# Kernel optimization log

Hardware: AMD Instinct MI355X
Metric: run time of the kernel (lower is better)

Reference implementation:

```python
import jax, jax.numpy as jnp
from jax import lax
import numpy as np

D_MODEL = 1024
BATCH = 8
SEQ = 8192
DEPTH = 4
DEC_BATCH = 32
DEC_SEQ = 64
PAST_LEN = 2048

CHUNK = 64
HEAD_DIM = 64
A_HEADS = 4
A_BAND_CHUNKS = 8
A_REL_MAX = 128
A_REL_SIZE = (CHUNK - 1) + A_REL_MAX + 1
MLA_HEADS = 4
MLA_Q_RANK = 256
MLA_KV_RANK = 256
MLA_NOPE = 128
MLA_ROPE = 64
MLA_V = 128
SB_HEADS = 4
Q_BLOCK = 128
K_BLOCK = 128
Q_GROUPS = 8
BIG_POS = 2 ** 30
D_FF = 4 * D_MODEL
ROPE_THETA = 10000.0
EPS = 1e-6
NEG = -1e30
A_W = A_HEADS * HEAD_DIM
MLA_W = MLA_HEADS * MLA_V
SB_W = SB_HEADS * HEAD_DIM
MIX_W = A_W + MLA_W + SB_W
IN_COLS = 3 * A_W + MLA_Q_RANK + MLA_KV_RANK + MLA_ROPE + 3 * SB_W


def rmsnorm(x, g):
    xf = x.astype(jnp.float32)
    y = xf * lax.rsqrt(jnp.mean(xf * xf, axis=-1, keepdims=True) + EPS)
    return (y * g.astype(jnp.float32)).astype(x.dtype)


def rope(x, pos):
    half = x.shape[-1] // 2
    inv = ROPE_THETA ** (-jnp.arange(half, dtype=jnp.float32) / half)
    ang = pos.astype(jnp.float32)[:, None] * inv[None, :]
    shape = (1, pos.shape[0]) + (1,) * (x.ndim - 3) + (half,)
    cos, sin = jnp.cos(ang).reshape(shape), jnp.sin(ang).reshape(shape)
    x1, x2 = x[..., :half], x[..., half:]
    return jnp.concatenate([x1 * cos - x2 * sin, x1 * sin + x2 * cos], axis=-1).astype(x.dtype)


def _split_proj(h, pos, w_in, g_cq, g_ckv):
    B, S, _ = h.shape
    sizes = [A_W, A_W, A_W, MLA_Q_RANK, MLA_KV_RANK, MLA_ROPE, SB_W, SB_W, SB_W]
    cuts = [int(c) for c in np.cumsum(sizes)[:-1]]
    p = jnp.einsum('bsd,de->bse', h, w_in)
    qa, ka, va, cq, ckv, kr, qc, kc, vc = jnp.split(p, cuts, axis=-1)
    hd = lambda t: t.reshape(B, S, -1, HEAD_DIM)
    return (hd(qa), hd(ka), hd(va), rmsnorm(cq, g_cq), rmsnorm(ckv, g_ckv), rope(kr, pos),
            hd(qc), hd(kc), hd(vc))


def _rel_bias(rel, dist):
    idx = jnp.clip(dist, -(CHUNK - 1), A_REL_MAX) + (CHUNK - 1)
    return rel[:, idx].astype(jnp.float32)


def _band_prompt(q, k, v, rel):
    B, S, H, d = q.shape
    nc = S // CHUNK
    nb = A_BAND_CHUNKS + 1
    blk = lambda t: t.reshape(B, nc, CHUNK, H, d)

    def band(t):
        tp = jnp.pad(blk(t), ((0, 0), (A_BAND_CHUNKS, 0), (0, 0), (0, 0), (0, 0)))
        return jnp.concatenate([tp[:, i:i + nc] for i in range(nb)], axis=2)

    kb, vb = band(k), band(v)
    kpos = jnp.arange(nb * CHUNK)
    dist = A_BAND_CHUNKS * CHUNK + jnp.arange(CHUNK)[:, None] - kpos[None, :]
    bias = _rel_bias(rel, dist)
    valid = (jnp.arange(nc)[:, None] + kpos[None, :] // CHUNK) >= A_BAND_CHUNKS
    s = jnp.einsum('bcqhd,bckhd->bchqk', blk(q), kb).astype(jnp.float32) * HEAD_DIM ** -0.5 + bias[None, None]
    s = jnp.where(valid[None, :, None, None, :], s, NEG)
    p = jax.nn.softmax(s, axis=-1).astype(v.dtype)
    return jnp.einsum('bchqk,bckhd->bcqhd', p, vb).reshape(B, S, H, d)


def _band_sample(q, k, v, rel, n_cached):
    T, K = q.shape[1], k.shape[1]
    dist = (n_cached + jnp.arange(T))[:, None] - jnp.arange(K)[None, :]
    s = jnp.einsum('bqhd,bkhd->bhqk', q, k).astype(jnp.float32) * HEAD_DIM ** -0.5 + _rel_bias(rel, dist)[None]
    p = jax.nn.softmax(s, axis=-1).astype(v.dtype)
    return jnp.einsum('bhqk,bkhd->bqhd', p, v)


def _mla_q(cq, pos, w_uq):
    q = jnp.einsum('bsr,rhe->bshe', cq, w_uq)
    return q[..., :MLA_NOPE], rope(q[..., MLA_NOPE:], pos)


def _mla_kv(ckv, w_ukv):
    kv = jnp.einsum('bsr,rhe->bshe', ckv, w_ukv)
    return kv[..., :MLA_NOPE], kv[..., MLA_NOPE:]


def _mla_core(qn, qp, qpos, kn, kp, v, kpos):
    s = (jnp.einsum('bqhe,bkhe->bhqk', qn, kn).astype(jnp.float32)
         + jnp.einsum('bqhr,bkr->bhqk', qp, kp).astype(jnp.float32)) * (MLA_NOPE + MLA_ROPE) ** -0.5
    vis = (kpos[None, :] // CHUNK) <= (qpos[:, None] // CHUNK)
    s = jnp.where(vis, s, NEG)
    p = jax.nn.softmax(s, axis=-1).astype(v.dtype)
    return jnp.einsum('bhqk,bkhe->bqhe', p, v)


def _sb_core(q, qpos, k, v, kpos):
    B, K, H, d = k.shape
    pad = (-K) % K_BLOCK
    k = jnp.pad(k, ((0, 0), (0, pad), (0, 0), (0, 0)))
    v = jnp.pad(v, ((0, 0), (0, pad), (0, 0), (0, 0)))
    kpos = jnp.pad(kpos, (0, pad), constant_values=BIG_POS)
    nk = (K + pad) // K_BLOCK
    kb = k.reshape(B, nk, K_BLOCK, H, d)
    vb = v.reshape(B, nk, K_BLOCK, H, d)
    z = jnp.einsum('bqhd,bnjhd->bhqnj', q, kb).astype(jnp.float32) * HEAD_DIM ** -0.5
    causal = kpos.reshape(nk, K_BLOCK)[None] < qpos[:, None, None]
    l = jnp.where(causal, jax.nn.log_sigmoid(-z), 0.0)
    idx = jnp.arange(K_BLOCK)
    tri = (idx[:, None] >= idx[None, :]).astype(jnp.float32)
    inner = jnp.einsum('bhqnj,jk->bhqnk', l, tri)
    bidx = jnp.arange(nk)
    later = jnp.einsum('bhqm,mn->bhqn', inner[..., 0],
                       (bidx[:, None] > bidx[None, :]).astype(jnp.float32))
    a = jnp.where(causal, jnp.exp(jnp.minimum(z + inner + later[..., None], 0.0)), 0.0)
    return jnp.einsum('bhqnj,bnjhd->bqhd', a.astype(v.dtype), vb)


def _causal_sweep(core, qs, qpos, kvs, kpos):
    S = qpos.shape[0]
    nb = S // Q_BLOCK
    ng = min(Q_GROUPS, nb)
    bounds = [(i * nb) // ng for i in range(ng + 1)]
    outs = []
    for g0, g1 in zip(bounds[:-1], bounds[1:]):
        q0, q1, n = g0 * Q_BLOCK, g1 * Q_BLOCK, g1 - g0
        ks = tuple(t[:, :q1] for t in kvs)
        kp = kpos[:q1]
        blk = lambda t: jnp.moveaxis(t[:, q0:q1].reshape((t.shape[0], n, Q_BLOCK) + t.shape[2:]), 1, 0)
        xs = tuple(blk(t) for t in qs) + (qpos[q0:q1].reshape(n, Q_BLOCK),)
        out = lax.map(lambda a: core(*a[:-1], a[-1], *ks, kp), xs)
        out = jnp.moveaxis(out, 0, 1)
        outs.append(out.reshape((out.shape[0], n * Q_BLOCK) + out.shape[3:]))
    return jnp.concatenate(outs, axis=1)


def _merge(oa, om, osb, g_oa, g_om, g_os, w_out):
    B, S = oa.shape[:2]
    cat = jnp.concatenate([rmsnorm(oa.reshape(B, S, A_W), g_oa),
                           rmsnorm(om.reshape(B, S, MLA_W), g_om),
                           rmsnorm(osb.reshape(B, S, SB_W), g_os)], axis=-1)
    return jnp.einsum('bse,ed->bsd', cat, w_out)


def _ffn(h, w_up, w_down):
    u = jax.nn.relu(jnp.einsum('bsd,df->bsf', h, w_up))
    return jnp.einsum('bsf,fd->bsd', u * u, w_down)


def _mix_prompt(h, pos, w_in, g_cq, g_ckv, w_uq, w_ukv, a_rel, g_oa, g_om, g_os, w_out):
    S = h.shape[1]
    qa, ka, va, cq, ckv, kr, qc, kc, vc = _split_proj(h, pos, w_in, g_cq, g_ckv)
    oa = _band_prompt(qa, ka, va, a_rel)
    qn, qp = _mla_q(cq, pos, w_uq)
    kn, vm = _mla_kv(ckv, w_ukv)
    om = _causal_sweep(_mla_core, (qn, qp), pos, (kn, kr, vm), pos)
    osb = _causal_sweep(_sb_core, (qc,), pos, (kc, vc), pos)
    y = _merge(oa, om, osb, g_oa, g_om, g_os, w_out)
    lc = min(A_BAND_CHUNKS * CHUNK, S)
    return y, (ka[:, -lc:], va[:, -lc:], ckv, kr, kc, vc)


def _mix_sample(h, c_ak, c_av, c_ckv, c_kr, c_sk, c_sv,
                w_in, g_cq, g_ckv, w_uq, w_ukv, a_rel, g_oa, g_om, g_os, w_out):
    T = h.shape[1]
    n_past = c_ckv.shape[1]
    n_band = c_ak.shape[1]
    pos = n_past + jnp.arange(T)
    kpos = jnp.arange(n_past + T)
    qa, ka, va, cq, ckv, kr, qc, kc, vc = _split_proj(h, pos, w_in, g_cq, g_ckv)
    k_band = jnp.concatenate([c_ak, ka], axis=1)
    v_band = jnp.concatenate([c_av, va], axis=1)
    oa = _band_sample(qa, k_band, v_band, a_rel, n_band)
    qn, qp = _mla_q(cq, pos, w_uq)
    kn, vm = _mla_kv(jnp.concatenate([c_ckv, ckv], axis=1), w_ukv)
    om = _mla_core(qn, qp, pos, kn, jnp.concatenate([c_kr, kr], axis=1), vm, kpos)
    osb = _sb_core(qc, pos, jnp.concatenate([c_sk, kc], axis=1), jnp.concatenate([c_sv, vc], axis=1), kpos)
    y = _merge(oa, om, osb, g_oa, g_om, g_os, w_out)
    return y, (k_band[:, -n_band:], v_band[:, -n_band:], ckv, kr, kc, vc)


def setup_inputs(seed: int = 0) -> dict:
    key = jax.random.key(seed)
    ks = jax.random.split(key, 26)
    f32 = jnp.float32
    nrm = lambda k, shape, scale: jax.random.normal(k, shape, f32) * scale
    gain = lambda k, shape: 1.0 + 0.02 * jax.random.normal(k, shape, f32)
    la = min(A_BAND_CHUNKS * CHUNK, PAST_LEN)
    return {
        "x_prompt": nrm(ks[0], (BATCH, SEQ, D_MODEL), 1.0),
        "x_sample": nrm(ks[1], (DEC_BATCH, DEC_SEQ, D_MODEL), 1.0),
        "cache_a_k": nrm(ks[2], (DEPTH, DEC_BATCH, la, A_HEADS, HEAD_DIM), 1.0),
        "cache_a_v": nrm(ks[3], (DEPTH, DEC_BATCH, la, A_HEADS, HEAD_DIM), 1.0),
        "cache_mla_ckv": nrm(ks[4], (DEPTH, DEC_BATCH, PAST_LEN, MLA_KV_RANK), 1.0),
        "cache_mla_krope": nrm(ks[5], (DEPTH, DEC_BATCH, PAST_LEN, MLA_ROPE), 1.0),
        "cache_sb_k": nrm(ks[6], (DEPTH, DEC_BATCH, PAST_LEN, SB_HEADS, HEAD_DIM), 1.0),
        "cache_sb_v": nrm(ks[7], (DEPTH, DEC_BATCH, PAST_LEN, SB_HEADS, HEAD_DIM), 1.0),
        "g_mix": gain(ks[8], (DEPTH, D_MODEL)),
        "w_in": nrm(ks[9], (DEPTH, D_MODEL, IN_COLS), D_MODEL ** -0.5),
        "g_cq": gain(ks[10], (DEPTH, MLA_Q_RANK)),
        "g_ckv": gain(ks[11], (DEPTH, MLA_KV_RANK)),
        "w_uq": nrm(ks[12], (DEPTH, MLA_Q_RANK, MLA_HEADS, MLA_NOPE + MLA_ROPE), MLA_Q_RANK ** -0.5),
        "w_ukv": nrm(ks[13], (DEPTH, MLA_KV_RANK, MLA_HEADS, MLA_NOPE + MLA_V), MLA_KV_RANK ** -0.5),
        "a_rel_bias": nrm(ks[14], (DEPTH, A_HEADS, A_REL_SIZE), 0.5),
        "g_out_a": gain(ks[15], (DEPTH, A_W)),
        "g_out_mla": gain(ks[16], (DEPTH, MLA_W)),
        "g_out_sb": gain(ks[17], (DEPTH, SB_W)),
        "w_out": nrm(ks[18], (DEPTH, MIX_W, D_MODEL), (2.0 * MIX_W) ** -0.5),
        "g_ffn": gain(ks[19], (DEPTH, D_MODEL)),
        "w_up": nrm(ks[20], (DEPTH, D_MODEL, D_FF), D_MODEL ** -0.5),
        "w_down": nrm(ks[21], (DEPTH, D_FF, D_MODEL), (2.0 * D_FF) ** -0.5),
        "g_final": gain(ks[22], (D_MODEL,)),
    }


def reference(x_prompt, x_sample, cache_a_k, cache_a_v, cache_mla_ckv, cache_mla_krope, cache_sb_k, cache_sb_v,
              g_mix, w_in, g_cq, g_ckv, w_uq, w_ukv, a_rel_bias, g_out_a, g_out_mla, g_out_sb, w_out,
              g_ffn, w_up, w_down, g_final):
    xp, xs = x_prompt, x_sample
# ... rest of the reference not shown
```

## Files before the change

kernel.hip:

```cpp
#include <hip/hip_runtime.h>
#include <cstdio>
#include <cstdint>
namespace pg8 {
#define PG8_LAS __attribute__((address_space(3)))
typedef unsigned short bf16_t;
typedef short bf16x8 __attribute__((ext_vector_type(8)));
typedef float f32x4 __attribute__((ext_vector_type(4)));
typedef unsigned u32x4 __attribute__((ext_vector_type(4)));
constexpr int BM = 256, BK = 64, HALF = 128, HTB = HALF * BK * 2  , STAGE_BYTES = 8 * HTB, NXCD = 8, WGM = 8;

__host__ __device__ __forceinline__ int lds_byte(int r, int c) { const int st = (r >> 4) * 2 + (c >> 5), rr = r & 15, cc = c & 31, ob = rr * 64 + cc * 2; return st * 1024 + (ob ^ (((ob >> 9) & 1) << 5)); }
__host__ __device__ __forceinline__ void stage_rc(int b, int& R, int& C) { const int st = b / 1024, sb = b % 1024, swz = sb ^ (((sb >> 9) & 1) << 5); R = (st >> 1) * 16 + swz / 64; C = (st & 1) * 32 + (swz % 64) / 2; }
__host__ __device__ __forceinline__ int perm32(int rho) { const int n = rho >> 4, i = rho & 15; return 8 * (i >> 2) + 4 * n + (i & 3); }

struct Unit { int pm, pn; };
struct Gemm { const bf16_t* A; const bf16_t* Bt; int M, N, K; };

struct StaticOrder {
    int nM, nN, nwg, G, c;
    __host__ __device__ void init(int M, int N, int G_, int c_) { nM = M / BM; nN = N / BM; nwg = nM * nN; G = G_; c = c_; }
    __host__ __device__ bool next(int i, Unit& u) const {
        const long L = (long)i * G + c; if (L >= nwg) return false;
        int wgid = (int)L; { const int q = nwg / NXCD, r = nwg % NXCD, xcd = wgid % NXCD, off = wgid / NXCD; wgid = (xcd < r ? xcd * (q + 1) : r * (q + 1) + (xcd - r) * q) + off; }
        const int nig = WGM * nN, gid = wgid / nig, fm = gid * WGM, gsz = (nM - fm) < WGM ? (nM - fm) : WGM;
// ... 389 lines not shown
                        const unsigned tb = (unsigned)WS_ROPE + (unsigned)(row_pos(row) * 32 + 16 * wc + 4 * fq) * 8u;
                        const f32x4 c01 = LD16F(ws, tb), c23 = LD16F(ws, tb + 16);
                        const f32x4 x1 = acc[ai][0][m][0] * s, x2 = acc[ai][0][m][1] * s;
                        const f32x4 o1 = {x1.x * c01.x - x2.x * c01.y, x1.y * c01.z - x2.y * c01.w, x1.z * c23.x - x2.z * c23.y, x1.w * c23.z - x2.w * c23.w};
                        const f32x4 o2 = {x1.x * c01.y + x2.x * c01.x, x1.y * c01.w + x2.y * c01.z, x1.z * c23.y + x2.z * c23.x, x1.w * c23.w + x2.w * c23.z};
                        const unsigned ro = (unsigned)WS_KR + (unsigned)(row * 64 + 32 * wc + 4 * fq) * 2u; ST8(ws, ro, pk4(o1)); ST8(ws, ro + 32, pk4(o2));
                        bool hasf; const unsigned fo = out_row_boff(3, l, row, hasf) + (unsigned)(16 * wc + 4 * fq) * 4u;
                        ST16F(out, fo, o1); ST16F(out, fo + 128, o2);
                        asm volatile("" ::: "memory"); }
            }
        }
    }
};

struct EpiQup {
    static constexpr bool PERM = false, AFTER_DRAIN = false;
    unsigned char* ws;
    __device__ __forceinline__ void operator()(const f32x4 (&acc)[2][2][4][2], const pg8::Unit& u, int wr, int wc, int fr, int fq) const {
        const int row0 = u.pm * 256 + wr * 64 + fr;
        const int c00 = u.pn * 256 + wc * 32, e00 = c00 % 192, c01_ = c00 + 128, e01 = c01_ % 192;
#pragma unroll
        for (int ai = 0; ai < 2; ++ai)
#pragma unroll
            for (int m = 0; m < 4; ++m) { const int row = row0 + ai * 128 + m * 16; const unsigned ro = (unsigned)WS_QM + (unsigned)(row * 768 + 4 * fq) * 2u; const int pos = row_pos(row);
#pragma unroll
                for (int bj = 0; bj < 2; ++bj) { const int c0 = bj ? c01_ : c00, e0 = bj ? e01 : e00;
                    if (e0 >= 128) {
                        const unsigned tb = (unsigned)WS_ROPE + (unsigned)(pos * 32 + 16 * ((e0 - 128) >> 5) + 4 * fq) * 8u;
                        const f32x4 c01 = LD16F(ws, tb), c23 = LD16F(ws, tb + 16);
                        const f32x4 x1 = acc[ai][bj][m][0], x2 = acc[ai][bj][m][1];
                        const f32x4 o1 = {x1.x * c01.x - x2.x * c01.y, x1.y * c01.z - x2.y * c01.w, x1.z * c23.x - x2.z * c23.y, x1.w * c23.z - x2.w * c23.w};
                        const f32x4 o2 = {x1.x * c01.y + x2.x * c01.x, x1.y * c01.w + x2.y * c01.z, x1.z * c23.y + x2.z * c23.x, x1.w * c23.w + x2.w * c23.z};
                        ST8(ws, ro + c0 * 2, pk4(o1)); ST8(ws, ro + c0 * 2 + 32, pk4(o2));
                    } else {
                        ST8(ws, ro + c0 * 2, pk4(acc[ai][bj][m][0])); ST8(ws, ro + c0 * 2 + 32, pk4(acc[ai][bj][m][1]));
                    } }
                asm volatile("" ::: "memory"); }
    }
};
struct EpiKVup {
    static constexpr bool PERM = false, AFTER_DRAIN = false;
    unsigned char* ws;
    __device__ __forceinline__ void operator()(const f32x4 (&acc)[2][2][4][2], const pg8::Unit& u, int wr, int wc, int fr, int fq) const {
        const unsigned off0 = ((unsigned)(u.pm * 256 + wr * 64 + fr) * 512u + (unsigned)(u.pn * 128 + wc * 32 + 4 * fq)) * 2u;
#pragma unroll
        for (int ai = 0; ai < 2; ++ai)
#pragma unroll
            for (int m = 0; m < 4; ++m) { const unsigned ro = off0 + (unsigned)(ai * 128 + m * 16) * 1024u;
#pragma unroll
                for (int n = 0; n < 2; ++n) { ST8(ws, (unsigned)WS_KN + ro + n * 32, pk4(acc[ai][0][m][n])); ST8(ws, (unsigned)WS_VM + ro + n * 32, pk4(acc[ai][1][m][n])); }
                asm volatile("" ::: "memory"); }
    }
};
struct EpiResid {
    static constexpr bool PERM = false, AFTER_DRAIN = false;
    unsigned char* ws; unsigned ssq_off;
    __device__ __forceinline__ void operator()(const f32x4 (&acc)[2][2][4][2], const pg8::Unit& u, int wr, int wc, int fr, int fq) const {
        const int row0 = u.pm * 256 + wr * 64 + fr, cl = u.pn * 256 + wc * 32 + 4 * fq;
#pragma unroll
        for (int ai = 0; ai < 2; ++ai)
#pragma unroll
            for (int m = 0; m < 4; ++m) { const int row = row0 + ai * 128 + m * 16; const unsigned ro = (unsigned)WS_X + (unsigned)(row * DM + cl) * 2u; float part = 0.f;
#pragma unroll
                for (int bj = 0; bj < 2; ++bj)
#pragma unroll
                    for (int n = 0; n < 2; ++n) { const u32x2 xb = *(const u32x2*)((const char*)ws + ro + bj * 256 + n * 32); const f32x4 a = acc[ai][bj][m][n];
                        const f32x4 v = {bf_lo(xb.x) + a.x, bf_hi(xb.x) + a.y, bf_lo(xb.y) + a.z, bf_hi(xb.y) + a.w};
                        const u32x2 w = pk4(v); ST8(ws, ro + bj * 256 + n * 32, w);
                        const f32x4 q = {bf_lo(w.x), bf_hi(w.x), bf_lo(w.y), bf_hi(w.y)}; part += sq4(q); }
                part += __shfl_xor(part, 16); part += __shfl_xor(part, 32);
                if (fq == 0) *(float*)((char*)ws + ssq_off + (unsigned)(row * 16 + 4 * u.pn + wc) * 4u) = part;
                asm volatile("" ::: "memory"); }
    }
};
struct EpiFfnUp {
    static constexpr bool PERM = true, AFTER_DRAIN = false;
    unsigned char* ws;
    __device__ __forceinline__ void operator()(const f32x4 (&acc)[2][2][4][2], const pg8::Unit& u, int wr, int wc, int fr, int fq) const {
        const int row0 = u.pm * 256 + wr * 64 + fr, cl = u.pn * 256 + wc * 32 + 8 * fq;
#pragma unroll
        for (int ai = 0; ai < 2; ++ai)
#pragma unroll
            for (int m = 0; m < 4; ++m) { const int row = row0 + ai * 128 + m * 16; const float s = row_rs((const float*)(ws + WS_SSQB), row, fq); const unsigned ro = (unsigned)WS_U + ((unsigned)row * DFF + (unsigned)cl) * 2u;
#pragma unroll
                for (int bj = 0; bj < 2; ++bj) { f32x4 v0 = acc[ai][bj][m][0] * s, v1 = acc[ai][bj][m][1] * s;
                    v0 = __builtin_elementwise_max(v0, (f32x4){0.f, 0.f, 0.f, 0.f}); v1 = __builtin_elementwise_max(v1, (f32x4){0.f, 0.f, 0.f, 0.f});
                    v0 = v0 * v0; v1 = v1 * v1;
                    u32x4 w; w.x = pk2(v0.x, v0.y); w.y = pk2(v0.z, v0.w); w.z = pk2(v1.x, v1.y); w.w = pk2(v1.z, v1.w);
                    *(u32x4*)((char*)ws + ro + bj * 256) = w; }
                asm volatile("" ::: "memory"); }
    }
};

template <class Map>
__device__ __forceinline__ void tr_item(const float* W, int K, int Nsrc, bf16_t* WT, int Ndst, const float* rowgain, LAS float* scr, int item, int lane, const Map& map) {
    const int nblk = Ndst / 32, kb = item / nblk, nb = item % nblk, k0 = 64 * kb, n0 = 32 * nb;
    float cs = 1.f; const int sc = map(n0 + (lane & 31), cs);
#pragma unroll 8
    for (int i = 0; i < 32; ++i) { const int kk = 2 * i + (lane >> 5); float v = 0.f;
        if (sc >= 0) { v = W[(size_t)(k0 + kk) * Nsrc + sc] * cs; if (rowgain) v *= rowgain[k0 + kk]; }
        scr[kk * 33 + (lane & 31)] = v; }
    LDS_WAIT(); asm volatile("" ::: "memory");
    const int c = lane & 7;
#pragma unroll
    for (int j = 0; j < 4; ++j) { const int n = (lane >> 3) + 8 * j; const LAS float* s = scr + (8 * c) * 33 + n;
        u32x4 o; o.x = pk2(s[0 * 33], s[1 * 33]); o.y = pk2(s[2 * 33], s[3 * 33]); o.z = pk2(s[4 * 33], s[5 * 33]); o.w = pk2(s[6 * 33], s[7 * 33]);
        *(u32x4*)(WT + (size_t)(n0 + n) * K + k0 + 8 * c) = o; }
    LDS_WAIT(); asm volatile("" ::: "memory");
}
struct MapIdent { __device__ __forceinline__ int operator()(int n, float& cs) const { cs = 1.f; return n; } };
struct MapWin { __device__ __forceinline__ int operator()(int n, float& cs) const {
    const int t = n >> 8, c = n & 255; cs = (t == 0) ? 0.125f * LOG2E : (t == 5) ? 0.125f : 1.f;
    if (t < 5) return n;
    if (t < 8) return 1344 + (n - 1280);
    if (c >= 64) return -1;
    return 1280 + 16 * (c >> 5) + (c & 15) + 32 * ((c >> 4) & 1); } };
struct MapWuq { __device__ __forceinline__ int operator()(int n, float& cs) const {
    cs = 0.07216878364870322f * LOG2E;
    const int h = n / 192, e = n % 192; if (e < 128) return n;
    const int p = e - 128; return h * 192 + 128 + 16 * (p >> 5) + (p & 15) + 32 * ((p >> 4) & 1); } };

__device__ __forceinline__ void prologue(const Ctx& C) {
    LAS float* scr = (LAS float*)(C.lds + C.wave * 16384);
    constexpr int I_IN = (DM / 64) * (NIN / 32), I_UQ = (256 / 64) * (768 / 32), I_UKV = (256 / 64) * (1024 / 32), I_OUT = (DM / 64) * (DM / 32), I_UP = (DM / 64) * (DFF / 32), I_DN = (DFF / 64) * (DM / 32);
    constexpr int I_L = I_IN + I_UQ + I_UKV + I_OUT + I_UP + I_DN;
    for (int it = C.gw; it < DEPTH * I_L; it += C.ngw) {
        const int l = it / I_L; int r = it % I_L;
        if (r < I_IN) { tr_item(CIN(9) + (size_t)l * DM * INC, DM, INC, WSP(bf16_t, WS_WIN) + (size_t)l * NIN * DM, NIN, CIN(8) + l * DM, scr, r, C.lane, MapWin()); continue; } r -= I_IN;
        if (r < I_UQ) { tr_item(CIN(12) + (size_t)l * 256 * 768, 256, 768, WSP(bf16_t, WS_WUQ) + (size_t)l * 768 * 256, 768, nullptr, scr, r, C.lane, MapWuq()); continue; } r -= I_UQ;
        if (r < I_UKV) { tr_item(CIN(13) + (size_t)l * 256 * 1024, 256, 1024, WSP(bf16_t, WS_WUKV) + (size_t)l * 1024 * 256, 1024, nullptr, scr, r, C.lane, MapIdent()); continue; } r -= I_UKV;
        if (r < I_OUT) { tr_item(CIN(18) + (size_t)l * DM * DM, DM, DM, WSP(bf16_t, WS_WOUT) + (size_t)l * DM * DM, DM, nullptr, scr, r, C.lane, MapIdent()); continue; } r -= I_OUT;
        if (r < I_UP) { tr_item(CIN(20) + (size_t)l * DM * DFF, DM, DFF, WSP(bf16_t, WS_WUP) + (size_t)l * DFF * DM, DFF, CIN(19) + l * DM, scr, r, C.lane, MapIdent()); continue; } r -= I_UP;
        tr_item(CIN(21) + (size_t)l * DFF * DM, DFF, DM, WSP(bf16_t, WS_WDN) + (size_t)l * DM * DFF, DM, nullptr, scr, r, C.lane, MapIdent());
    }
    {
        float* tab = WSP(float, WS_ROPE);
        for (int e = C.gw * 64 + C.lane; e < 8192 * 32; e += C.ngw * 64) {
            const int pos = e >> 5, i = e & 31;
            double inv = 1.0; for (int k = 0; k < i; ++k) inv *= 0.74989420933245582730;
            const float ang = (float)pos * (float)inv;
            const double a = (double)ang, n = __builtin_rint(a * 0.15915494309189533577), r = (a - n * 6.283185307179586232) - n * 2.449293598294706414e-16, r2 = r * r;
            double s = 1.0, c = 1.0;
#pragma unroll
            for (int k = 13; k >= 1; --k) { s = 1.0 - r2 * (1.0 / (double)((2 * k) * (2 * k + 1))) * s; c = 1.0 - r2 * (1.0 / (double)((2 * k - 1) * (2 * k))) * c; }
            tab[2 * e] = (float)c; tab[2 * e + 1] = (float)(r * s);
        }
    }
    {
        bf16_t* X = WSP(bf16_t, WS_X); float* ssq = WSP(float, WS_SSQA);
        for (int row = C.gw; row < T; row += C.ngw) {
            const float* xr = (row < TP) ? CIN(0) + (size_t)row * DM : CIN(1) + (size_t)(row - TP) * DM;
            f32x4 v[4]; u32x2 w[4]; float s = 0.f;
#pragma unroll
            for (int j = 0; j < 4; ++j) { v[j] = *(const f32x4*)(xr + 256 * j + 4 * C.lane); w[j] = pk4(v[j]);
                const f32x4 q = {bf_lo(w[j].x), bf_hi(w[j].x), bf_lo(w[j].y), bf_hi(w[j].y)}; s += sq4(q); }
#pragma unroll
            for (int o = 1; o < 64; o <<= 1) s += __shfl_xor(s, o);
#pragma unroll
            for (int j = 0; j < 4; ++j) *(u32x2*)(X + (size_t)row * DM + 256 * j + 4 * C.lane) = w[j];
            if (C.lane < 16) ssq[(size_t)row * 16 + C.lane] = (C.lane == 0) ? s : 0.f;
        }
    }
}

__device__ __forceinline__ void convert_caches(const Ctx& C, int l) {
    constexpr int SEGC = 524288;
    const int gt = C.gw * 64 + C.lane, ngt = C.ngw * 64;
    for (int ci = gt; ci < 15 * SEGC; ci += ngt) {
        const int seg = ci / SEGC; const size_t e0 = (size_t)(ci % SEGC) * 8;
        const float* src; bf16_t* dst; size_t eo = e0;
        if (seg < 2) { src = CIN(2 + seg) + (size_t)l * DBATCH * LA * 256; dst = WSP(bf16_t, seg == 0 ? WS_KA : WS_VA) + (size_t)T * 256; }
        else if (seg < 6) { eo = e0 + (size_t)(seg - 2) * 4194304; src = CIN(6) + (size_t)l * DBATCH * PAST * 256; dst = WSP(bf16_t, WS_KC) + (size_t)T * 256; }
        else if (seg < 10) { eo = e0 + (size_t)(seg - 6) * 4194304; src = CIN(7) + (size_t)l * DBATCH * PAST * 256; dst = WSP(bf16_t, WS_VC) + (size_t)T * 256; }
        else if (seg < 14) { eo = e0 + (size_t)(seg - 10) * 4194304; src = CIN(4) + (size_t)l * DBATCH * PAST * 256; dst = WSP(bf16_t, WS_CKVN) + (size_t)T * 256; }
        else { src = CIN(5) + (size_t)l * DBATCH * PAST * 64; dst = WSP(bf16_t, WS_KR) + (size_t)T * 64; }
        const f32x4 a = *(const f32x4*)(src + eo), b = *(const f32x4*)(src + eo + 4);
        u32x4 w; w.x = pk2(a.x, a.y); w.y = pk2(a.z, a.w); w.z = pk2(b.x, b.y); w.w = pk2(b.z, b.w);
        size_t edst = eo;
        if (seg == 14) { const int c = (int)(eo & 63); edst = (eo & ~(size_t)63) + 32 * ((c & 31) >> 4) + 16 * (c >> 5) + (c & 15); }
        *(u32x4*)(dst + edst) = w;
        if (seg < 2) { const int bb = (int)(e0 / (LA * 256)), s = (int)(e0 / 256) % LA, c = (int)(e0 % 256);
            if (s >= DSEQ) { float* o = COUT + (seg == 0 ? OFF_SAK : OFF_SAV) + ((long)((l * DBATCH + bb) * LA + s - DSEQ)) * 256 + c; *(f32x4*)o = a; *(f32x4*)(o + 4) = b; } }
    }
}

__device__ __forceinline__ void norm_mixer(const Ctx& C, int l) {
    bf16_t* O = WSP(bf16_t, WS_O);
    const int lane = C.lane; const bool isM = (lane >= 16 && lane < 48);
    const float* g = lane < 16 ? CIN(15) + l * 256 + 16 * lane : isM ? CIN(16) + l * 512 + 16 * (lane - 16) : CIN(17) + l * 256 + 16 * (lane - 48);
    f32x4 gv[4];
#pragma unroll
    for (int j = 0; j < 4; ++j) gv[j] = *(const f32x4*)(g + 4 * j);
    for (int row = C.gw; row < T; row += C.ngw) {
        bf16_t* rp = O + (size_t)row * DM + 16 * lane;
        const u32x4 w0 = *(const u32x4*)rp, w1 = *(const u32x4*)(rp + 8);
        f32x4 v[4] = {{bf_lo(w0.x), bf_hi(w0.x), bf_lo(w0.y), bf_hi(w0.y)}, {bf_lo(w0.z), bf_hi(w0.z), bf_lo(w0.w), bf_hi(w0.w)},
                      {bf_lo(w1.x), bf_hi(w1.x), bf_lo(w1.y), bf_hi(w1.y)}, {bf_lo(w1.z), bf_hi(w1.z), bf_lo(w1.w), bf_hi(w1.w)}};
        float s = (sq4(v[0]) + sq4(v[1])) + (sq4(v[2]) + sq4(v[3]));
        s += __shfl_xor(s, 1); s += __shfl_xor(s, 2); s += __shfl_xor(s, 4); s += __shfl_xor(s, 8);
        const float so = __shfl_xor(s, 48);
        const float rs = isM ? rsqrtf((s + so) * (1.0f / 512.0f) + EPS) : rsqrtf(s * (1.0f / 256.0f) + EPS);
#pragma unroll
        for (int j = 0; j < 4; ++j) v[j] = v[j] * rs * gv[j];
        u32x4 o0, o1; o0.x = pk2(v[0].x, v[0].y); o0.y = pk2(v[0].z, v[0].w); o0.z = pk2(v[1].x, v[1].y); o0.w = pk2(v[1].z, v[1].w);
        o1.x = pk2(v[2].x, v[2].y); o1.y = pk2(v[2].z, v[2].w); o1.z = pk2(v[3].x, v[3].y); o1.w = pk2(v[3].z, v[3].w);
        *(u32x4*)rp = o0; *(u32x4*)(rp + 8) = o1;
    }
}

__device__ __forceinline__ void final_norm(const Ctx& C) {
    const bf16_t* X = WSP(bf16_t, WS_X); const float* ssq = WSP(float, WS_SSQA); const float* g = CIN(22);
    for (int row = C.gw; row < T; row += C.ngw) {
        const f32x4 p0 = *(const f32x4*)(ssq + (size_t)row * 16), p1 = *(const f32x4*)(ssq + (size_t)row * 16 + 4), p2 = *(const f32x4*)(ssq + (size_t)row * 16 + 8), p3 = *(const f32x4*)(ssq + (size_t)row * 16 + 12);
        const float tot = ((p0.x + p0.y) + (p0.z + p0.w)) + ((p1.x + p1.y) + (p1.z + p1.w)) + ((p2.x + p2.y) + (p2.z + p2.w)) + ((p3.x + p3.y) + (p3.z + p3.w));
        const float rs = rsqrtf(tot * (1.0f / DM) + EPS);
#pragma unroll
        for (int j = 0; j < 2; ++j) { const int c = 512 * j + 8 * C.lane; const u32x4 w = *(const u32x4*)(X + (size_t)row * DM + c);
            const f32x4 g0 = *(const f32x4*)(g + c), g1 = *(const f32x4*)(g + c + 4);
            const f32x4 a = {bf_lo(w.x) * rs * g0.x, bf_hi(w.x) * rs * g0.y, bf_lo(w.y) * rs * g0.z, bf_hi(w.y) * rs * g0.w};
            const f32x4 b = {bf_lo(w.z) * rs * g1.x, bf_hi(w.z) * rs * g1.y, bf_lo(w.w) * rs * g1.z, bf_hi(w.w) * rs * g1.w};
            float* o = COUT + OFF_Y + (size_t)row * DM + c; *(f32x4*)o = a; *(f32x4*)(o + 4) = b; }
    }
}

struct AttnDesc { int qrow0, nact, cq0, cbase, ncache, nbase, head; };

#define MFMA32(a, b, c) __builtin_amdgcn_mfma_f32_32x32x16_bf16((a), (b), (c), 0, 0, 0)
__device__ __forceinline__ s16x4 tr16(const LAS unsigned char* p) {
    typedef short v4i16_t __attribute__((ext_vector_type(4)));
    return __builtin_bit_cast(s16x4, __builtin_amdgcn_ds_read_tr16_b64_v4i16((LAS v4i16_t*)p)); }
__device__ __forceinline__ bf16x8 pack8(const f32x16& x, int s) {
    u32x4 p; p.x = pk2(x[8 * s + 0], x[8 * s + 1]); p.y = pk2(x[8 * s + 2], x[8 * s + 3]); p.z = pk2(x[8 * s + 4], x[8 * s + 5]); p.w = pk2(x[8 * s + 6], x[8 * s + 7]);
    return __builtin_bit_cast(bf16x8, p); }
__device__ __forceinline__ float half_max(float m) { auto rr = __builtin_amdgcn_permlane32_swap(__float_as_uint(m), __float_as_uint(m), false, false);
    return fmaxf(__uint_as_float(rr[0]), __uint_as_float(rr[1])); }
__device__ __forceinline__ float half_sum(float m) { auto rr = __builtin_amdgcn_permlane32_swap(__float_as_uint(m), __float_as_uint(m), false, false);
    return __uint_as_float(rr[0]) + __uint_as_float(rr[1]); }

template <int KIND>
__device__ __forceinline__ void attn_unit(const Ctx& C, const AttnDesc d, const bf16_t* Q, const bf16_t* K, const bf16_t* Kr, const bf16_t* V, bf16_t* O, const float* biasg) {
    constexpr int DQK = (KIND == 0) ? 192 : 64, DV = (KIND == 0) ? 128 : 64, NKS = DQK / 16, NDB = DV / 32;
    constexpr int QP = (KIND == 0) ? 768 : 256, KP = (KIND == 0) ? 512 : 256;
    constexpr int KSTR = (KIND == 0) ? 400 : 144, VSTR = (KIND == 0) ? 320 : 192;
    constexpr int STAGE = 64 * KSTR + 64 * VSTR, NP = (KIND == 0) ? 5 : 2;
    constexpr int LDS_TAB = 98304, LDS_FLAGS = LDS_MISC + 32;
    const int tid = C.tid, lane = C.lane, w = C.wave, r = lane & 31, hh = lane >> 5;
    const bool wact = w < d.nact;
    const int cw = d.cq0 + (w >> 1);
    const int ctop = d.cq0 + (d.nact == 8 ? 3 : 0);
    const int kmin = (KIND == 1) ? (d.cq0 > 8 ? d.cq0 - 8 : 0) : 0;
    const int nt = ctop - kmin + 1;
    const int qrow = d.qrow0 + 32 * w + r;
    bf16x8 qf[NKS];
    if (wact) {
#pragma unroll
        for (int ks = 0; ks < NKS; ++ks) qf[ks] = *(const bf16x8*)(Q + (size_t)qrow * QP + d.head * DQK + ks * 16 + hh * 8);
    } else {
#pragma unroll
        for (int ks = 0; ks < NKS; ++ks) qf[ks] = (bf16x8){0, 0, 0, 0, 0, 0, 0, 0};
    }
    if (KIND == 1) { if (tid < 192) ((LAS float*)(C.lds + LDS_TAB))[tid] = biasg[tid] * LOG2E; }
    f32x16 o[NDB];
#pragma unroll
    for (int db = 0; db < NDB; ++db)
#pragma unroll
        for (int i = 0; i < 16; ++i) o[db][i] = 0.f;
    float mrun = -1e30f, lsum = 0.f, Crun = 0.f; bool started = false;
    u32x4 st[NP];
#define kc_of(jt__) ((KIND == 2) ? (ctop - (jt__)) : (kmin + (jt__)))
#define STAGE_LOAD(jt_) do { const int kc_ = kc_of(jt_); const size_t rb_ = (size_t)(kc_ < d.ncache ? d.cbase + 64 * kc_ : d.nbase); \
        if (KIND == 0) { \
            _Pragma("unroll") for (int p_ = 0; p_ < 2; ++p_) { const int idx_ = p_ * 512 + tid; st[p_] = *(const u32x4*)(K + (rb_ + (idx_ >> 4)) * KP + d.head * 128 + (idx_ & 15) * 8); } \
            st[2] = *(const u32x4*)(Kr + (rb_ + (tid >> 3)) * 64 + (tid & 7) * 8); \
            _Pragma("unroll") for (int p_ = 0; p_ < 2; ++p_) { const int idx_ = p_ * 512 + tid; st[3 + p_] = *(const u32x4*)(V + (rb_ + (idx_ >> 4)) * KP + d.head * 128 + (idx_ & 15) * 8); } \
        } else { \
            st[0] = *(const u32x4*)(K + (rb_ + (tid >> 3)) * KP + d.head * 64 + (tid & 7) * 8); \
            st[1] = *(const u32x4*)(V + (rb_ + (tid >> 3)) * KP + d.head * 64 + (tid & 7) * 8); \
        } } while (0)
#define STAGE_STORE(buf_) do { LAS unsigned char* kb_ = C.lds + (buf_) * STAGE; LAS unsigned char* vb_ = kb_ + 64 * KSTR; \
        if (KIND == 0) { \
            _Pragma("unroll") for (int p_ = 0; p_ < 2; ++p_) { const int idx_ = p_ * 512 + tid; *(LAS u32x4*)(kb_ + (idx_ >> 4) * KSTR + (idx_ & 15) * 16) = st[p_]; } \
            *(LAS u32x4*)(kb_ + (tid >> 3) * KSTR + 256 + (tid & 7) * 16) = st[2]; \
            _Pragma("unroll") for (int p_ = 0; p_ < 2; ++p_) { const int idx_ = p_ * 512 + tid; *(LAS u32x4*)(vb_ + (idx_ >> 4) * VSTR + (idx_ & 15) * 16) = st[3 + p_]; } \
        } else { \
            *(LAS u32x4*)(kb_ + (tid >> 3) * KSTR + (tid & 7) * 16) = st[0]; \
            *(LAS u32x4*)(vb_ + (tid >> 3) * VSTR + (tid & 7) * 16) = st[1]; \
        } } while (0)
    STAGE_LOAD(0); STAGE_STORE(0);
    __syncthreads();
    const int q4 = (lane & 15) >> 2, p4 = lane & 3, blk = (lane >> 4) & 1;
    const int qin = 32 * (w & 1) + r;
    int buf = 0;
    for (int jt = 0; jt < nt; ++jt) {
        const bool more = jt + 1 < nt;
        if (more) STAGE_LOAD(jt + 1);
        const int kc = kc_of(jt);
        bool act = wact && kc <= cw;
        if (KIND == 1) act = act && (cw - kc <= 8);
        if (act) {
            const LAS unsigned char* Kb = C.lds + buf * STAGE; const LAS unsigned char* Vb = Kb + 64 * KSTR;
            f32x16 s0, s1;
#pragma unroll
            for (int i = 0; i < 16; ++i) { s0[i] = 0.f; s1[i] = 0.f; }
#pragma unroll
            for (int ks = 0; ks < NKS; ++ks) {
                const bf16x8 a0 = *(const LAS bf16x8*)(Kb + r * KSTR + ks * 32 + hh * 16);
                const bf16x8 a1 = *(const LAS bf16x8*)(Kb + (32 + r) * KSTR + ks * 32 + hh * 16);
                s0 = MFMA32(a0, qf[ks], s0); s1 = MFMA32(a1, qf[ks], s1);
            }
            if (KIND != 2) {
                if (KIND == 1) {
                    const LAS float* tab = (const LAS float*)(C.lds + LDS_TAB);
                    const int bc = kc - cw + 8;
                    if (bc <= 5) { const float cb = tab[191];
#pragma unroll
                        for (int i = 0; i < 16; ++i) { s0[i] += cb; s1[i] += cb; }
                    } else {
                        const int db0 = 64 * (8 - bc) + qin - 4 * hh;
#pragma unroll
                        for (int i = 0; i < 16; ++i) { const int d0 = db0 - ((i & 3) + 8 * (i >> 2)), d1 = d0 - 32;
                            s0[i] += tab[(d0 > 128 ? 128 : d0) + 63]; s1[i] += tab[(d1 > 128 ? 128 : d1) + 63]; }
                    }
                }
                float mx = fmaxf(s0[0], s1[0]);
#pragma unroll
                for (int i = 1; i < 16; ++i) mx = fmaxf(mx, fmaxf(s0[i], s1[i]));
                mx = half_max(mx);
                const float mn = fmaxf(mrun, mx), alpha = __builtin_amdgcn_exp2f(mrun - mn); mrun = mn;
                float ps = 0.f;
#pragma unroll
                for (int i = 0; i < 16; ++i) { s0[i] = __builtin_amdgcn_exp2f(s0[i] - mn); s1[i] = __builtin_amdgcn_exp2f(s1[i] - mn); ps += s0[i] + s1[i]; }
                lsum = lsum * alpha + ps;
#pragma unroll
                for (int db = 0; db < NDB; ++db)
#pragma unroll
                    for (int i = 0; i < 16; ++i) o[db][i] *= alpha;
            } else {
                started = true;
                const bool diag = (kc == cw);
#pragma unroll
                for (int kb = 1; kb >= 0; --kb) {
                    f32x16& sT = kb ? s1 : s0;
                    float lg[16], G[4], PG[4];
#pragma unroll
                    for (int i = 0; i < 16; ++i) { const float z = sT[i]; const bool valid = !diag || (32 * kb + (i & 3) + 8 * (i >> 2) + 4 * hh < qin);
                        const float sp = fmaxf(z, 0.f) + LN2 * __builtin_amdgcn_logf(1.0f + __builtin_amdgcn_exp2f(-fabsf(z) * LOG2E));
                        lg[i] = valid ? -sp : 0.f; sT[i] = valid ? z : -1e30f; }
#pragma unroll
                    for (int g = 0; g < 4; ++g) { G[g] = (lg[4 * g] + lg[4 * g + 1]) + (lg[4 * g + 2] + lg[4 * g + 3]); PG[g] = __shfl_xor(G[g], 32); }
                    float run = Crun;
#pragma unroll
                    for (int g = 3; g >= 0; --g) {
                        float cex = run + (hh == 0 ? PG[g] : 0.f);
#pragma unroll
                        for (int e = 3; e >= 0; --e) { const int i = 4 * g + e; const float arg = fminf(sT[i] + lg[i] + cex, 0.f);
                            cex += lg[i]; sT[i] = __builtin_amdgcn_exp2f(arg * LOG2E); }
                        run += G[g] + PG[g];
                    }
                    Crun = run;
                }
            }
#pragma unroll
            for (int s2 = 0; s2 < 4; ++s2) {
                const bf16x8 pf = pack8(s2 < 2 ? s0 : s1, s2 & 1);
#pragma unroll
                for (int db = 0; db < NDB; ++db) {
                    const LAS unsigned char* va = Vb + (16 * s2 + 4 * hh + q4) * VSTR + (32 * db + 16 * blk + 4 * p4) * 2;
                    const s16x4 lo = tr16(va), hi = tr16(va + 8 * VSTR);
                    const bf16x8 vf = {lo[0], lo[1], lo[2], lo[3], hi[0], hi[1], hi[2], hi[3]};
                    o[db] = MFMA32(vf, pf, o[db]);
                }
            }
        }
        if (more) STAGE_STORE(buf ^ 1);
        if (KIND == 2) {
            const bool done = !wact || (started && (__ballot(Crun > -104.0f) == 0ull));
            if (lane == 0) ((LAS unsigned*)(C.lds + LDS_FLAGS))[(jt & 1) * 8 + w] = done ? 1u : 0u;
        }
        __syncthreads();
        if (KIND == 2) {
            const LAS u32x4* fl = (const LAS u32x4*)(C.lds + LDS_FLAGS + (jt & 1) * 32);
            const u32x4 f0 = fl[0], f1 = fl[1];
            if ((f0.x & f0.y & f0.z & f0.w & f1.x & f1.y & f1.z & f1.w) != 0u) break;
        }
        buf ^= 1;
    }
#undef STAGE_LOAD
#undef STAGE_STORE
#undef kc_of
    if (wact) {
        float inv = 1.f;
        if (KIND != 2) { const float lt = half_sum(lsum); inv = 1.0f / lt; }
        bf16_t* op = O + (size_t)qrow * DM + d.head * DV;
#pragma unroll
        for (int db = 0; db < NDB; ++db)
#pragma unroll
            for (int g = 0; g < 4; ++g) { const f32x4 v = {o[db][4 * g] * inv, o[db][4 * g + 1] * inv, o[db][4 * g + 2] * inv, o[db][4 * g + 3] * inv};
                *(u32x2*)(op + 32 * db + 8 * g + 4 * hh) = pk4(v); }
    }
    __syncthreads();
}

constexpr int NU_ATT = 3456;
__device__ __forceinline__ void attn_phase(const Ctx& C, int l) {
    gu32* head = (gu32*)(CWS + WS_CTL) + CW_QUEUE + 64 * l;
    LAS unsigned* bc = (LAS unsigned*)(C.lds + LDS_MISC + 16);
    const bf16_t *QA = WSP(bf16_t, WS_QA), *KA = WSP(bf16_t, WS_KA), *VA = WSP(bf16_t, WS_VA), *QC = WSP(bf16_t, WS_QC), *KC = WSP(bf16_t, WS_KC), *VC = WSP(bf16_t, WS_VC);
    const bf16_t *QM = WSP(bf16_t, WS_QM), *KN = WSP(bf16_t, WS_KN), *VM = WSP(bf16_t, WS_VM), *KR = WSP(bf16_t, WS_KR);
    bf16_t* O = WSP(bf16_t, WS_O);
    for (;;) {
        if (C.tid == 0) bc[0] = __hip_atomic_fetch_add(head, 1u, __ATOMIC_RELAXED, __HIP_MEMORY_SCOPE_AGENT);
        __syncthreads();
        const int u = (int)bc[0];
        __syncthreads();
        if (u >= NU_ATT) break;
        AttnDesc d;
        if (u < 1152) {
            if (u < 1024) { const int qb = 31 - (u >> 5), bh = u & 31, b = bh >> 2; d.head = bh & 3; d.qrow0 = b * SEQ + 256 * qb; d.nact = 8; d.cq0 = 4 * qb; d.cbase = b * SEQ; d.ncache = 1 << 20; d.nbase = 0; }
            else { const int i = u - 1024, b = i >> 2; d.head = i & 3; d.qrow0 = TP + 64 * b; d.nact = 2; d.cq0 = PAST / 64; d.cbase = T + b * PAST; d.ncache = PAST / 64; d.nbase = TP + 64 * b; }
            attn_unit<0>(C, d, QM, KN, KR, VM, O + 256, nullptr);
        } else if (u < 2304) {
            if (u < 2176) { const int i = u - 1152, g = 31 - (i >> 5), bh = i & 31, b = bh >> 2; d.head = bh & 3; d.qrow0 = b * SEQ + 256 * g; d.nact = 8; d.cq0 = 4 * g; d.cbase = b * SEQ; d.ncache = 1 << 20; d.nbase = 0; }
            else { const int i = u - 2176, b = i >> 2; d.head = i & 3; d.qrow0 = TP + 64 * b; d.nact = 2; d.cq0 = LA / 64; d.cbase = T + b * LA; d.ncache = LA / 64; d.nbase = TP + 64 * b; }
            attn_unit<1>(C, d, QA, KA, nullptr, VA, O, CIN(14) + (size_t)(l * 4 + d.head) * 192);
        } else {
            if (u < 3328) { const int i = u - 2304, qb = 31 - (i >> 5), bh = i & 31, b = bh >> 2; d.head = bh & 3; d.qrow0 = b * SEQ + 256 * qb; d.nact = 8; d.cq0 = 4 * qb; d.cbase = b * SEQ; d.ncache = 1 << 20; d.nbase = 0; }
            else { const int i = u - 3328, b = i >> 2; d.head = i & 3; d.qrow0 = TP + 64 * b; d.nact = 2; d.cq0 = PAST / 64; d.cbase = T + b * PAST; d.ncache = PAST / 64; d.nbase = TP + 64 * b; }
            attn_unit<2>(C, d, QC, KC, nullptr, VC, O + 768, nullptr);
        }
    }
}

constexpr int PH_PER_LAYER = 7, N_PHASES = 1 + DEPTH * PH_PER_LAYER + 1;

__global__ void __launch_bounds__(NTHREADS, 2) mk_fwd(Args args) {
    extern __shared__ __attribute__((aligned(16))) unsigned char lds_raw[];
    Ctx C;
    C.lds = (LAS unsigned char*)lds_raw;
    const int wave0 = __builtin_amdgcn_readfirstlane((int)threadIdx.x >> 6);
    C.wave = wave0; C.bid = blockIdx.x; C.lane = fresh_lane(); C.tid = C.wave * 64 + C.lane;
    C.G = gridDim.x; C.gw = blockIdx.x * NWAVES + C.wave; C.ngw = C.G * NWAVES;
    C.a = &args; C.ws_ = (unsigned long long)args.ws; C.out_ = (unsigned long long)args.out;
    for (int u = C.tid; u < (LDS_BYTES - LDS_MISC) / 4; u += NTHREADS) ((LAS unsigned*)(C.lds + LDS_MISC))[u] = 0u;
    __syncthreads();
    unsigned* ctl = (unsigned*)(CWS + WS_CTL);
    const int lo = args.ph_lo, hi = args.ph_hi;
    const bool one = (hi - lo) > 1;
    XcdBarrier bar; bar.bar = ctl + CW_BAR; bar.x = 0; bar.st = nullptr;
    if (one) bar = xcd_barrier_post(ctl + CW_BAR, (volatile LAS unsigned*)(C.lds + LDS_MISC), C.tid == 0);
#ifndef MK_EN
#define MK_EN 0xffff
#endif
#define IN(k) (lo <= (k) && (k) < hi)
#define FRESH() do { unsigned z_; asm volatile("s_mov_b32 %0, 0" : "=s"(z_)); C.ws_ = (unsigned long long)args.ws + z_; C.out_ = (unsigned long long)args.out + z_; \
    C.wave = wave0 + (int)z_; C.bid = (int)blockIdx.x + (int)z_; C.G = (int)gridDim.x + (int)z_; C.gw = C.bid * NWAVES + C.wave; C.ngw = C.G * NWAVES; C.lane = fresh_lane(); C.tid = C.wave * 64 + C.lane; } while (0)
#define SEAM(k) do { if (IN(k) && IN((k) + 1)) { const int l_ = fresh_lane(); xcd_barrier(bar, C.wave == 0 && l_ == 0); } } while (0)
    LAS unsigned char* ring = C.lds;

    if ((MK_EN & 1) && IN(0)) { FRESH(); prologue(C); } SEAM(0);

    for (int l = 0; l < DEPTH; ++l) {
        const int p0 = 1 + l * PH_PER_LAYER;
        if ((MK_EN & 2) && IN(p0)) {
            FRESH();
            pg8::Gemm g{WSP(bf16_t, WS_X), WSP(bf16_t, WS_WIN) + (size_t)l * NIN * DM, T, NIN, DM}; pg8::StaticOrder S; S.init(T, NIN, C.G, C.bid);
            EpiIn E{CWS, COUT, l, CIN(10) + l * 256, CIN(11) + l * 256, (LAS float*)(C.lds + LDS_XCH)};
            pg8::gemm_phase<EpiIn, pg8::StaticOrder, true, true>(ring, g, S, E, C.wave);
            FRESH(); convert_caches(C, l);
        }
        SEAM(p0);
        if ((MK_EN & 4) && IN(p0 + 1)) {
            FRESH();
            if (MK_EN & 0x1000) { pg8::Gemm g{WSP(bf16_t, WS_CQN), WSP(bf16_t, WS_WUQ) + (size_t)l * 768 * 256, T, 768, 256}; pg8::StaticOrder S; S.init(T, 768, C.G, C.bid);
              EpiQup E{CWS};
              pg8::gemm_phase<EpiQup, pg8::StaticOrder, true, true>(ring, g, S, E, C.wave); }
            FRESH();
            if (MK_EN & 0x2000) { pg8::Gemm g{WSP(bf16_t, WS_CKVN), WSP(bf16_t, WS_WUKV) + (size_t)l * 1024 * 256, EC, 1024, 256}; pg8::StaticOrder S; S.init(EC, 1024, C.G, C.bid);
              EpiKVup E{CWS};
              pg8::gemm_phase<EpiKVup, pg8::StaticOrder, true, true>(ring, g, S, E, C.wave); }
        }
        SEAM(p0 + 1);
        if ((MK_EN & 8) && IN(p0 + 2)) { FRESH(); attn_phase(C, l); }
        SEAM(p0 + 2);
        if ((MK_EN & 16) && IN(p0 + 3)) { FRESH(); norm_mixer(C, l); }
        SEAM(p0 + 3);
        if ((MK_EN & 32) && IN(p0 + 4)) {
            FRESH();
            pg8::Gemm g{WSP(bf16_t, WS_O), WSP(bf16_t, WS_WOUT) + (size_t)l * DM * DM, T, DM, DM}; pg8::StaticOrder S; S.init(T, DM, C.G, C.bid);
            EpiResid E{CWS, (unsigned)WS_SSQB};
            pg8::gemm_phase<EpiResid, pg8::StaticOrder, true, true>(ring, g, S, E, C.wave);
        }
        SEAM(p0 + 4);
        if ((MK_EN & 64) && IN(p0 + 5)) {
            FRESH();
            pg8::Gemm g{WSP(bf16_t, WS_X), WSP(bf16_t, WS_WUP) + (size_t)l * DFF * DM, T, DFF, DM}; pg8::StaticOrder S; S.init(T, DFF, C.G, C.bid);
            EpiFfnUp E{CWS};
            pg8::gemm_phase<EpiFfnUp, pg8::StaticOrder, true, true>(ring, g, S, E, C.wave);
        }
        SEAM(p0 + 5);
        if ((MK_EN & 128) && IN(p0 + 6)) {
            FRESH();
            pg8::Gemm g{WSP(bf16_t, WS_U), WSP(bf16_t, WS_WDN) + (size_t)l * DM * DFF, T, DM, DFF}; pg8::StaticOrder S; S.init(T, DM, C.G, C.bid);
            EpiResid E{CWS, (unsigned)WS_SSQA};
            pg8::gemm_phase<EpiResid, pg8::StaticOrder, true, true>(ring, g, S, E, C.wave);
        }
        SEAM(p0 + 6);
    }
    if ((MK_EN & 256) && IN(N_PHASES - 1)) { FRESH(); final_norm(C); }
#undef IN
#undef SEAM
}

#ifndef MK_SPLIT
#define MK_SPLIT 0
#endif
extern "C" void kernel_launch(void* const* d_in, const int* in_sizes, int n_in, void* d_out, int out_size, void* d_ws, size_t ws_size, hipStream_t stream) {
    static int grid = 0;
    if (grid == 0) {
        if (n_in != 23 || (long)out_size != OUT_TOTAL || ws_size < WS_END) { fprintf(stderr, "kernel_launch: unexpected shapes: n_in %d out %d ws %zu (need %zu)\n", n_in, out_size, ws_size, (size_t)WS_END); grid = -1; return; }
        int dev = 0, cus = 0;
        if (hipGetDevice(&dev) != hipSuccess || hipDeviceGetAttribute(&cus, hipDeviceAttributeMultiprocessorCount, dev) != hipSuccess) { grid = -1; return; }
        if (hipFuncSetAttribute((const void*)mk_fwd, hipFuncAttributeMaxDynamicSharedMemorySize, LDS_BYTES) != hipSuccess) { fprintf(stderr, "kernel_launch: hipFuncSetAttribute failed\n"); grid = -1; return; }
        int per_cu = 0;
        if (hipOccupancyMaxActiveBlocksPerMultiprocessor(&per_cu, (const void*)mk_fwd, NTHREADS, LDS_BYTES) != hipSuccess || per_cu < 1) fprintf(stderr, "kernel_launch: occupancy query reports %d\n", per_cu);
        (void)hipGetLastError();
        grid = cus;
    }
    if (grid < 0) return;
    if (hipMemsetAsync((char*)d_ws + WS_CTL, 0, CTL_BYTES, stream) != hipSuccess) return;
    Args a{};
    for (int i = 0; i < 23; ++i) a.in[i] = (const float*)d_in[i];
    a.out = (float*)d_out; a.ws = (unsigned char*)d_ws;
#if MK_SPLIT
    for (int p = 0; p < N_PHASES; ++p) { a.ph_lo = p; a.ph_hi = p + 1; hipLaunchKernelGGL(mk_fwd, dim3(grid), dim3(NTHREADS), LDS_BYTES, stream, a); }
#else
    a.ph_lo = 0; a.ph_hi = N_PHASES;
    hipLaunchKernelGGL(mk_fwd, dim3(grid), dim3(NTHREADS), LDS_BYTES, stream, a);
#endif
}
```

Baseline: 12.60 ms.

## Software-pipeline K/V LDS loads in attention and add lazy softmax rescaling

The attention inner loop now double-buffers K fragment loads and prefetches transposed V fragments ahead of the PV MFMAs, with sched_barriers so LDS reads overlap matrix work. The online softmax skips the running-max update and output rescale unless some lane's new max exceeds the old one by more than 8 (log2 units), which removes most exp and multiply work on the accumulators. This raises register pressure and allows exp values up to 2^8 before rescaling. Also adds MK_DUP-gated duplicate-phase timing hooks (off by default), a per-layer queue-slot parameter, and SEAM barrier tweaks.

```diff
diff --git a/kernel.hip b/kernel.hip
--- a/kernel.hip
+++ b/kernel.hip
@@ -715,11 +715,21 @@
             f32x16 s0, s1;
 #pragma unroll
             for (int i = 0; i < 16; ++i) { s0[i] = 0.f; s1[i] = 0.f; }
-#pragma unroll
-            for (int ks = 0; ks < NKS; ++ks) {
-                const bf16x8 a0 = *(const LAS bf16x8*)(Kb + r * KSTR + ks * 32 + hh * 16);
-                const bf16x8 a1 = *(const LAS bf16x8*)(Kb + (32 + r) * KSTR + ks * 32 + hh * 16);
-                s0 = MFMA32(a0, qf[ks], s0); s1 = MFMA32(a1, qf[ks], s1);
+            const LAS unsigned char* kp0 = Kb + r * KSTR + hh * 16; const LAS unsigned char* kp1 = kp0 + 32 * KSTR;
+            bf16x8 kA0 = *(const LAS bf16x8*)(kp0), kA1 = *(const LAS bf16x8*)(kp1), kB0, kB1;
+            const LAS unsigned char* vp = Vb + (4 * hh + q4) * VSTR + (16 * blk + 4 * p4) * 2;
+            s16x4 vA[NDB][2], vB[NDB][2];
+#define VLD(s2_, buf_) do { _Pragma("unroll") for (int db_ = 0; db_ < NDB; ++db_) { buf_[db_][0] = tr16(vp + (16 * (s2_)) * VSTR + 64 * db_); buf_[db_][1] = tr16(vp + (16 * (s2_) + 8) * VSTR + 64 * db_); } } while (0)
+#define VCAT(x_) ((bf16x8){x_[0][0], x_[0][1], x_[0][2], x_[0][3], x_[1][0], x_[1][1], x_[1][2], x_[1][3]})
+#pragma unroll
+            for (int ks = 0; ks < NKS; ks += 2) {
+                kB0 = *(const LAS bf16x8*)(kp0 + (ks + 1) * 32); kB1 = *(const LAS bf16x8*)(kp1 + (ks + 1) * 32);
+                s0 = MFMA32(kA0, qf[ks], s0); s1 = MFMA32(kA1, qf[ks], s1);
+                __builtin_amdgcn_sched_barrier(0);
+                if (ks + 2 < NKS) { kA0 = *(const LAS bf16x8*)(kp0 + (ks + 2) * 32); kA1 = *(const LAS bf16x8*)(kp1 + (ks + 2) * 32); }
+                else VLD(0, vA);
+                s0 = MFMA32(kB0, qf[ks + 1], s0); s1 = MFMA32(kB1, qf[ks + 1], s1);
+                __builtin_amdgcn_sched_barrier(0);
             }
             if (KIND != 2) {
                 if (KIND == 1) {
@@ -739,15 +749,17 @@
 #pragma unroll
                 for (int i = 1; i < 16; ++i) mx = fmaxf(mx, fmaxf(s0[i], s1[i]));
                 mx = half_max(mx);
-                const float mn = fmaxf(mrun, mx), alpha = __builtin_amdgcn_exp2f(mrun - mn); mrun = mn;
+                if (__any(mx > mrun + 8.0f)) {
+                    const float mn = fmaxf(mrun, mx), alpha = __builtin_amdgcn_exp2f(mrun - mn); mrun = mn; lsum *= alpha;
+#pragma unroll
+                    for (int db = 0; db < NDB; ++db)
+#pragma unroll
+                        for (int i = 0; i < 16; ++i) o[db][i] *= alpha;
+                }
                 float ps = 0.f;
 #pragma unroll
-                for (int i = 0; i < 16; ++i) { s0[i] = __builtin_amdgcn_exp2f(s0[i] - mn); s1[i] = __builtin_amdgcn_exp2f(s1[i] - mn); ps += s0[i] + s1[i]; }
-                lsum = lsum * alpha + ps;
-#pragma unroll
-                for (int db = 0; db < NDB; ++db)
-#pragma unroll
-                    for (int i = 0; i < 16; ++i) o[db][i] *= alpha;
+                for (int i = 0; i < 16; ++i) { s0[i] = __builtin_amdgcn_exp2f(s0[i] - mrun); s1[i] = __builtin_amdgcn_exp2f(s1[i] - mrun); ps += s0[i] + s1[i]; }
+                lsum += ps;
             } else {
                 started = true;
                 const bool diag = (kc == cw);
@@ -773,17 +785,23 @@
                     Crun = run;
                 }
             }
-#pragma unroll
-            for (int s2 = 0; s2 < 4; ++s2) {
-                const bf16x8 pf = pack8(s2 < 2 ? s0 : s1, s2 & 1);
-#pragma unroll
-                for (int db = 0; db < NDB; ++db) {
-                    const LAS unsigned char* va = Vb + (16 * s2 + 4 * hh + q4) * VSTR + (32 * db + 16 * blk + 4 * p4) * 2;
-                    const s16x4 lo = tr16(va), hi = tr16(va + 8 * VSTR);
-                    const bf16x8 vf = {lo[0], lo[1], lo[2], lo[3], hi[0], hi[1], hi[2], hi[3]};
-                    o[db] = MFMA32(vf, pf, o[db]);
-                }
-            }
+            { VLD(1, vB); const bf16x8 pf = pack8(s0, 0);
+#pragma unroll
+              for (int db = 0; db < NDB; ++db) o[db] = MFMA32(VCAT(vA[db]), pf, o[db]);
+              __builtin_amdgcn_sched_barrier(0); }
+            { VLD(2, vA); const bf16x8 pf = pack8(s0, 1);
+#pragma unroll
+              for (int db = 0; db < NDB; ++db) o[db] = MFMA32(VCAT(vB[db]), pf, o[db]);
+              __builtin_amdgcn_sched_barrier(0); }
+            { VLD(3, vB); const bf16x8 pf = pack8(s1, 0);
+#pragma unroll
+              for (int db = 0; db < NDB; ++db) o[db] = MFMA32(VCAT(vA[db]), pf, o[db]);
+              __builtin_amdgcn_sched_barrier(0); }
+            { const bf16x8 pf = pack8(s1, 1);
+#pragma unroll
+              for (int db = 0; db < NDB; ++db) o[db] = MFMA32(VCAT(vB[db]), pf, o[db]); }
+#undef VLD
+#undef VCAT
         }
         if (more) STAGE_STORE(buf ^ 1);
         if (KIND == 2) {
@@ -815,8 +833,8 @@
 }
 
 constexpr int NU_ATT = 3456;
-__device__ __forceinline__ void attn_phase(const Ctx& C, int l) {
-    gu32* head = (gu32*)(CWS + WS_CTL) + CW_QUEUE + 64 * l;
+__device__ __forceinline__ void attn_phase(const Ctx& C, int l, int qslot) {
+    gu32* head = (gu32*)(CWS + WS_CTL) + CW_QUEUE + 64 * qslot;
     LAS unsigned* bc = (LAS unsigned*)(C.lds + LDS_MISC + 16);
     const bf16_t *QA = WSP(bf16_t, WS_QA), *KA = WSP(bf16_t, WS_KA), *VA = WSP(bf16_t, WS_VA), *QC = WSP(bf16_t, WS_QC), *KC = WSP(bf16_t, WS_KC), *VC = WSP(bf16_t, WS_VC);
     const bf16_t *QM = WSP(bf16_t, WS_QM), *KN = WSP(bf16_t, WS_KN), *VM = WSP(bf16_t, WS_VM), *KR = WSP(bf16_t, WS_KR);
@@ -864,10 +882,14 @@
 #ifndef MK_EN
 #define MK_EN 0xffff
 #endif
+#ifndef MK_DUP
+#define MK_DUP 0
+#endif
 #define IN(k) (lo <= (k) && (k) < hi)
 #define FRESH() do { unsigned z_; asm volatile("s_mov_b32 %0, 0" : "=s"(z_)); C.ws_ = (unsigned long long)args.ws + z_; C.out_ = (unsigned long long)args.out + z_; \
     C.wave = wave0 + (int)z_; C.bid = (int)blockIdx.x + (int)z_; C.G = (int)gridDim.x + (int)z_; C.gw = C.bid * NWAVES + C.wave; C.ngw = C.G * NWAVES; C.lane = fresh_lane(); C.tid = C.wave * 64 + C.lane; } while (0)
-#define SEAM(k) do { if (IN(k) && IN((k) + 1)) { const int l_ = fresh_lane(); xcd_barrier(bar, C.wave == 0 && l_ == 0); } } while (0)
+#define SEAM(k) do { if (IN(k) && IN((k) + 1)) { const int l_ = fresh_lane(); unsigned zb_; asm volatile("s_mov_b32 %0, 0" : "=s"(zb_)); XcdBarrier b2_ = bar; b2_.bar = bar.bar + zb_; b2_.x = bar.x + zb_; \
+    xcd_barrier(b2_, wave0 + (int)zb_ == 0 && l_ == 0); } } while (0)
     LAS unsigned char* ring = C.lds;
 
     if ((MK_EN & 1) && IN(0)) { FRESH(); prologue(C); } SEAM(0);
@@ -891,9 +913,23 @@
             if (MK_EN & 0x2000) { pg8::Gemm g{WSP(bf16_t, WS_CKVN), WSP(bf16_t, WS_WUKV) + (size_t)l * 1024 * 256, EC, 1024, 256}; pg8::StaticOrder S; S.init(EC, 1024, C.G, C.bid);
               EpiKVup E{CWS};
               pg8::gemm_phase<EpiKVup, pg8::StaticOrder, true, true>(ring, g, S, E, C.wave); }
+#if (MK_DUP & 2)
+            FRESH();
+            { pg8::Gemm g{WSP(bf16_t, WS_CQN), WSP(bf16_t, WS_WUQ) + (size_t)l * 768 * 256, T, 768, 256}; pg8::StaticOrder S; S.init(T, 768, C.G, C.bid);
+              EpiQup E{CWS};
+              pg8::gemm_phase<EpiQup, pg8::StaticOrder, true, true>(ring, g, S, E, C.wave); }
+            FRESH();
+            { pg8::Gemm g{WSP(bf16_t, WS_CKVN), WSP(bf16_t, WS_WUKV) + (size_t)l * 1024 * 256, EC, 1024, 256}; pg8::StaticOrder S; S.init(EC, 1024, C.G, C.bid);
+              EpiKVup E{CWS};
+              pg8::gemm_phase<EpiKVup, pg8::StaticOrder, true, true>(ring, g, S, E, C.wave); }
+#endif
         }
         SEAM(p0 + 1);
-        if ((MK_EN & 8) && IN(p0 + 2)) { FRESH(); attn_phase(C, l); }
+        if ((MK_EN & 8) && IN(p0 + 2)) { FRESH(); attn_phase(C, l, l);
+#if (MK_DUP & 4)
+            FRESH(); attn_phase(C, l, l + 4);
+#endif
+        }
         SEAM(p0 + 2);
         if ((MK_EN & 16) && IN(p0 + 3)) { FRESH(); norm_mixer(C, l); }
         SEAM(p0 + 3);
@@ -909,6 +945,11 @@
             pg8::Gemm g{WSP(bf16_t, WS_X), WSP(bf16_t, WS_WUP) + (size_t)l * DFF * DM, T, DFF, DM}; pg8::StaticOrder S; S.init(T, DFF, C.G, C.bid);
             EpiFfnUp E{CWS};
             pg8::gemm_phase<EpiFfnUp, pg8::StaticOrder, true, true>(ring, g, S, E, C.wave);
+#if (MK_DUP & 8)
+            FRESH();
+            { pg8::Gemm g2{WSP(bf16_t, WS_X), WSP(bf16_t, WS_WUP) + (size_t)l * DFF * DM, T, DFF, DM}; pg8::StaticOrder S2; S2.init(T, DFF, C.G, C.bid); EpiFfnUp E2{CWS};
+              pg8::gemm_phase<EpiFfnUp, pg8::StaticOrder, true, true>(ring, g2, S2, E2, C.wave); }
+#endif
         }
         SEAM(p0 + 5);
         if ((MK_EN & 128) && IN(p0 + 6)) {
```

New measurement: 12.26 ms. 1.03x faster.
